# Performance work log

Hardware: AMD Instinct MI355X
Metric: run time of the kernel (lower is better)

The kernel has to match this reference:

```python
"""One inference step of a 1-layer hybrid streaming encoder (Hymba-style parallel head groups: GLA + HGRN2), with a Conformer-style macaron pair of half-step SwiGLU FFNs.

Layer (pre-RMSNorm, plain residual adds):
  x = x + 1/2 * SwiGLU1(RMSNorm(x))
  h = RMSNorm(x); p = h @ w_in (one combined projection, columns partitioned over the GLA and HGRN2 head groups)
  x = x + concat(GLA(p_gla), HGRN2(p_hgrn)) @ w_out
  x = x + 1/2 * SwiGLU2(RMSNorm(x))
then one final RMSNorm.
Both mixers are per-frame causal linear recurrences S_t = diag(a_t) S_{t-1} + k_t^T v_t, o_t = q_t S_t,
evaluated chunkwise (blocks of CHUNK frames for the first-chunk group, one block of DEC_SEQ frames for the later chunk).

Inputs:
  x_prompt   (BATCH, SEQ, D_MODEL)          first SEQ frames of BATCH new streams (no history)
  x_sample   (DEC_BATCH, DEC_SEQ, D_MODEL)  next frames of DEC_BATCH running streams
  state_gla  (DEPTH, DEC_BATCH, GLA_HEADS, GLA_DK, GLA_DV)       carried GLA matrix state
  state_hgrn (DEPTH, DEC_BATCH, HG_HEADS, HG_EXPAND, HG_HEAD_DIM) carried HGRN2 expanded state
  weights (stacked over DEPTH)
Outputs (tuple):
  y_prompt          (BATCH, SEQ, D_MODEL)
  y_sample          (DEC_BATCH, DEC_SEQ, D_MODEL)
  state_gla_prompt  (DEPTH, BATCH, GLA_HEADS, GLA_DK, GLA_DV)
  state_hgrn_prompt (DEPTH, BATCH, HG_HEADS, HG_EXPAND, HG_HEAD_DIM)
  state_gla_sample  (DEPTH, DEC_BATCH, GLA_HEADS, GLA_DK, GLA_DV)
  state_hgrn_sample (DEPTH, DEC_BATCH, HG_HEADS, HG_EXPAND, HG_HEAD_DIM)
"""
import jax, jax.numpy as jnp
from jax import lax

D_MODEL = 1024
BATCH = 4
SEQ = 8192
DEPTH = 1
DEC_BATCH = 8
DEC_SEQ = 32

CHUNK = 64
GLA_HEADS = 4
GLA_DK = 64
GLA_DV = 128
GLA_GATE_RANK = 16
GLA_GATE_NORM = 16.0
HG_HEADS = 4
HG_EXPAND = 128
HG_HEAD_DIM = 128
D_FF = 2816
EPS = 1e-6
D_IN = 2 * GLA_HEADS * GLA_DK + 2 * GLA_HEADS * GLA_DV + GLA_GATE_RANK + 2 * HG_HEADS * HG_EXPAND + 2 * HG_HEADS * HG_HEAD_DIM
D_MIX = GLA_HEADS * GLA_DV + HG_HEADS * HG_HEAD_DIM


def _split_indices():
    sizes = (GLA_HEADS * GLA_DK, GLA_HEADS * GLA_DK, GLA_HEADS * GLA_DV, GLA_HEADS * GLA_DV, GLA_GATE_RANK,
             HG_HEADS * HG_EXPAND, HG_HEADS * HG_EXPAND, HG_HEADS * HG_HEAD_DIM, HG_HEADS * HG_HEAD_DIM)
    idx, acc = [], 0
    for s in sizes[:-1]:
        acc += s
        idx.append(acc)
    return idx


def _rmsnorm(x, g):
    xf = x.astype(jnp.float32)
    y = xf * lax.rsqrt(jnp.mean(xf * xf, axis=-1, keepdims=True) + EPS) * g.astype(jnp.float32)
    return y.astype(x.dtype)


def _swiglu(h, w_gate, w_up, w_down):
    return (jax.nn.silu(h @ w_gate) * (h @ w_up)) @ w_down


def _gated_head_norm(o, g, gate):
    o = o * lax.rsqrt(jnp.mean(o * o, axis=-1, keepdims=True) + EPS) * g.astype(jnp.float32)
    return o * jax.nn.silu(gate.astype(jnp.float32))


def _chunked_gated_recurrence(q, k, v, log_a, s0, L):
    """Per-frame causal S_t = diag(exp(log_a_t)) S_{t-1} + k_t^T v_t, o_t = q_t S_t, in blocks of L frames.
    q,k,log_a: (B,T,H,dk); v: (B,T,H,dv); s0: (B,H,dk,dv). Returns o (B,T,H,dv) f32, S_T (B,H,dk,dv) f32."""
    B, T, H, dk = q.shape
    dv = v.shape[-1]
    N = T // L

    def to_blocks(a):
        return a.astype(jnp.float32).reshape(B, N, L, H, a.shape[-1]).transpose(1, 0, 3, 2, 4)

    causal = jnp.tril(jnp.ones((L, L), dtype=bool))[:, :, None]

    def step(S, blk):
        qc, kc, vc, gc = blk
        b = jnp.cumsum(gc, axis=-2)
        decay = jnp.exp(jnp.where(causal, b[..., :, None, :] - b[..., None, :, :], -jnp.inf))
        scores = jnp.einsum('bhid,bhijd,bhjd->bhij', qc, decay, kc)
        o = jnp.einsum('bhid,bhde->bhie', qc * jnp.exp(b), S) + jnp.einsum('bhij,bhje->bhie', scores, vc)
        b_last = b[..., -1:, :]
        S = S * jnp.exp(b_last[..., 0, :])[..., None] + jnp.einsum('bhjd,bhje->bhde', kc * jnp.exp(b_last - b), vc)
        return S, o

    S, o = lax.scan(step, s0.astype(jnp.float32), (to_blocks(q), to_blocks(k), to_blocks(v), to_blocks(log_a)))
    o = o.transpose(1, 0, 3, 2, 4).reshape(B, T, H, dv)
    return o, S


def _mixer(h, w_in, gla_gate_up, gla_gate_bias, gla_onorm, hg_onorm, lb, s_gla, s_hg, L):
    B, T, _ = h.shape
    proj = h @ w_in
    gq, gk, gv, gr, gd, hq, hf, hi, hgate = jnp.split(proj, _split_indices(), axis=-1)
    gla_log_a = jax.nn.log_sigmoid((gd @ gla_gate_up + gla_gate_bias).astype(jnp.float32)) / GLA_GATE_NORM
    q = gq.reshape(B, T, GLA_HEADS, GLA_DK) * (GLA_DK ** -0.5)
    k = gk.reshape(B, T, GLA_HEADS, GLA_DK)
    v = gv.reshape(B, T, GLA_HEADS, GLA_DV)
    o_gla, s_gla_new = _chunked_gated_recurrence(q, k, v, gla_log_a.reshape(B, T, GLA_HEADS, GLA_DK), s_gla, L)
    o_gla = _gated_head_norm(o_gla, gla_onorm, gr.reshape(B, T, GLA_HEADS, GLA_DV))
    z = hf.astype(jnp.float32).reshape(B, T, HG_HEADS, HG_EXPAND)
    lb = lb.reshape(HG_HEADS, HG_EXPAND)
    f = lb + (1.0 - lb) * jax.nn.sigmoid(z)
    hk = (1.0 - lb) * jax.nn.sigmoid(-z)
    hqs = jax.nn.silu(hq.astype(jnp.float32)).reshape(B, T, HG_HEADS, HG_EXPAND)
    hv = hi.reshape(B, T, HG_HEADS, HG_HEAD_DIM)
    o_hg, s_hg_new = _chunked_gated_recurrence(hqs, hk, hv, jnp.log(f), s_hg, L)
    o_hg = _gated_head_norm(o_hg, hg_onorm, hgate.reshape(B, T, HG_HEADS, HG_HEAD_DIM))
    o = jnp.concatenate([o_gla.reshape(B, T, -1), o_hg.reshape(B, T, -1)], axis=-1)
    return o.astype(h.dtype), s_gla_new, s_hg_new


def _trunk(x, s_gla, s_hg, L, params, lb_all):
    (norm_ffn1, ffn1_w_gate, ffn1_w_up, ffn1_w_down, norm_mix, w_in, gla_gate_up, gla_gate_bias,
     gla_onorm, hg_onorm, w_out, norm_ffn2, ffn2_w_gate, ffn2_w_up, ffn2_w_down, norm_final) = params
    new_gla, new_hg = [], []
    for l in range(DEPTH):
        x = x + 0.5 * _swiglu(_rmsnorm(x, norm_ffn1[l]), ffn1_w_gate[l], ffn1_w_up[l], ffn1_w_down[l])
        mix, sg, sh = _mixer(_rmsnorm(x, norm_mix[l]), w_in[l], gla_gate_up[l], gla_gate_bias[l],
                             gla_onorm[l], hg_onorm[l], lb_all[l], s_gla[l], s_hg[l], L)
        x = x + mix @ w_out[l]
        x = x + 0.5 * _swiglu(_rmsnorm(x, norm_ffn2[l]), ffn2_w_gate[l], ffn2_w_up[l], ffn2_w_down[l])
        new_gla.append(sg)
        new_hg.append(sh)
    return _rmsnorm(x, norm_final), jnp.stack(new_gla), jnp.stack(new_hg)


def setup_inputs(seed: int = 0) -> dict:
    key = jax.random.key(seed)
    ks = jax.random.split(key, 24)
    f32 = jnp.float32
    nrm = lambda k, shape, s: jax.random.normal(k, shape, f32) * s
    gain = lambda k, shape: 1.0 + 0.01 * jax.random.normal(k, shape, f32)
    return {
        "x_prompt": nrm(ks[0], (BATCH, SEQ, D_MODEL), 1.0),
        "x_sample": nrm(ks[1], (DEC_BATCH, DEC_SEQ, D_MODEL), 1.0),
        "state_gla": nrm(ks[2], (DEPTH, DEC_BATCH, GLA_HEADS, GLA_DK, GLA_DV), 1.0),
        "state_hgrn": nrm(ks[3], (DEPTH, DEC_BATCH, HG_HEADS, HG_EXPAND, HG_HEAD_DIM), 1.0),
        "norm_ffn1": gain(ks[4], (DEPTH, D_MODEL)),
        "ffn1_w_gate": nrm(ks[5], (DEPTH, D_MODEL, D_FF), D_MODEL ** -0.5),
        "ffn1_w_up": nrm(ks[6], (DEPTH, D_MODEL, D_FF), D_MODEL ** -0.5),
        "ffn1_w_down": nrm(ks[7], (DEPTH, D_FF, D_MODEL), D_FF ** -0.5),
        "norm_mix": gain(ks[8], (DEPTH, D_MODEL)),
        "w_in": nrm(ks[9], (DEPTH, D_MODEL, D_IN), D_MODEL ** -0.5),
        "gla_gate_up": nrm(ks[10], (DEPTH, GLA_GATE_RANK, GLA_HEADS * GLA_DK), GLA_GATE_RANK ** -0.5),
        "gla_gate_bias": nrm(ks[11], (DEPTH, GLA_HEADS * GLA_DK), 0.01),
        "gla_onorm": gain(ks[12], (DEPTH, GLA_DV)),
        "hg_lower_bound_logits": nrm(ks[13], (DEPTH + 1, HG_HEADS * HG_EXPAND), 0.1),
        "hg_onorm": gain(ks[14], (DEPTH, HG_HEAD_DIM)),
        "w_out": nrm(ks[15], (DEPTH, D_MIX, D_MODEL), D_MIX ** -0.5),
        "norm_ffn2": gain(ks[16], (DEPTH, D_MODEL)),
        "ffn2_w_gate": nrm(ks[17], (DEPTH, D_MODEL, D_FF), D_MODEL ** -0.5),
        "ffn2_w_up": nrm(ks[18], (DEPTH, D_MODEL, D_FF), D_MODEL ** -0.5),
        "ffn2_w_down": nrm(ks[19], (DEPTH, D_FF, D_MODEL), D_FF ** -0.5),
        "norm_final": gain(ks[20], (D_MODEL,)),
    }


def reference(x_prompt, x_sample, state_gla, state_hgrn, norm_ffn1, ffn1_w_gate, ffn1_w_up, ffn1_w_down,
              norm_mix, w_in, gla_gate_up, gla_gate_bias, gla_onorm, hg_lower_bound_logits, hg_onorm, w_out,
              norm_ffn2, ffn2_w_gate, ffn2_w_up, ffn2_w_down, norm_final):
    params = (norm_ffn1, ffn1_w_gate, ffn1_w_up, ffn1_w_down, norm_mix, w_in, gla_gate_up, gla_gate_bias,
              gla_onorm, hg_onorm, w_out, norm_ffn2, ffn2_w_gate, ffn2_w_up, ffn2_w_down, norm_final)
    lb_all = jnp.cumsum(jax.nn.softmax(hg_lower_bound_logits.astype(jnp.float32), axis=0), axis=0)
    Bp = x_prompt.shape[0]
    zero_gla = jnp.zeros((DEPTH, Bp, GLA_HEADS, GLA_DK, GLA_DV), jnp.float32)
    zero_hg = jnp.zeros((DEPTH, Bp, HG_HEADS, HG_EXPAND, HG_HEAD_DIM), jnp.float32)
    L_prompt = min(CHUNK, x_prompt.shape[1])
    y_prompt, gla_p, hg_p = _trunk(x_prompt, zero_gla, zero_hg, L_prompt, params, lb_all)
    y_sample, gla_s, hg_s = _trunk(x_sample, state_gla, state_hgrn, x_sample.shape[1], params, lb_all)
    sd_g, sd_h = state_gla.dtype, state_hgrn.dtype
    return (y_prompt, y_sample, gla_p.astype(sd_g), hg_p.astype(sd_h), gla_s.astype(sd_g), hg_s.astype(sd_h))
```

## Files before the change

### kernel.hip

```cpp
#include <hip/hip_runtime.h>
#include <hip/hip_cooperative_groups.h>
#include <cstdio>
#include <cstdint>
namespace cg = cooperative_groups;
namespace pg8 {
#define PG8_LAS __attribute__((address_space(3)))
typedef unsigned short bf16_t;
typedef short bf16x8 __attribute__((ext_vector_type(8)));
typedef float f32x4 __attribute__((ext_vector_type(4)));
typedef unsigned u32x4 __attribute__((ext_vector_type(4)));
constexpr int BM = 256, BK = 64, HALF = 128, HTB = HALF * BK * 2  , STAGE_BYTES = 8 * HTB, NXCD = 8, WGM = 8;

__host__ __device__ __forceinline__ int lds_byte(int r, int c) { const int st = (r >> 4) * 2 + (c >> 5), rr = r & 15, cc = c & 31, ob = rr * 64 + cc * 2; return st * 1024 + (ob ^ (((ob >> 9) & 1) << 5)); }
__host__ __device__ __forceinline__ void stage_rc(int b, int& R, int& C) { const int st = b / 1024, sb = b % 1024, swz = sb ^ (((sb >> 9) & 1) << 5); R = (st >> 1) * 16 + swz / 64; C = (st & 1) * 32 + (swz % 64) / 2; }
__host__ __device__ __forceinline__ int perm32(int rho) { const int n = rho >> 4, i = rho & 15; return 8 * (i >> 2) + 4 * n + (i & 3); }

struct Unit { int pm, pn; };
struct Gemm { const bf16_t* A; const bf16_t* Bt; int M, N, K; };

struct StaticOrder {
    int nM, nN, nwg, G, c;
    __host__ __device__ void init(int M, int N, int G_, int c_) { nM = M / BM; nN = N / BM; nwg = nM * nN; G = G_; c = c_; }
    __host__ __device__ bool next(int i, Unit& u) const {
        const long L = (long)i * G + c; if (L >= nwg) return false;
// ... 321 lines not shown
    if (seg == 0) { *(RLAS f32x2*)(lds + L::OFF_D + 8 * dp) = alast; *(RLAS f32x2*)(lds + L::OFF_E + 8 * dp) = aref; }
    REC_BAR();
    if (tid < DK) dtot *= *(RLAS float*)(lds + L::OFF_D + 4 * tid);
    f32x4 O[4];
    if (DO_OUT) {
        const int it = wave >> 1;
#pragma unroll
        for (int jj = 0; jj < 2; ++jj) {
            const int jt = 2 * (wave & 1) + jj; f32x4 acc = {0.f, 0.f, 0.f, 0.f};
            if (jt <= it) {
#pragma unroll
                for (int s = 0; s < L::NKS; ++s) {
                    const bf16x8 kf = *(RLAS bf16x8*)(lds + L::OFF_K + (16 * jt + r) * L::PK + (32 * s + 8 * g) * 2);
                    const bf16x8 qf = *(RLAS bf16x8*)(lds + L::OFF_Q + (16 * it + r) * L::PK + (32 * s + 8 * g) * 2);
                    acc = __builtin_amdgcn_mfma_f32_16x16x32_bf16(kf, qf, acc, 0, 0, 0);
                }
            }
            const int i = 16 * it + r, j = 16 * jt + 4 * g;
            u32x2 pw; pw.x = pkbf(j <= i ? acc[0] : 0.f, j + 1 <= i ? acc[1] : 0.f); pw.y = pkbf(j + 2 <= i ? acc[2] : 0.f, j + 3 <= i ? acc[3] : 0.f);
            *(RLAS u32x2*)(lds + L::OFF_P + i * L::PP + j * 2) = pw;
        }
#pragma unroll
        for (int m = 0; m < 4; ++m) O[m] = (f32x4){0.f, 0.f, 0.f, 0.f};
#pragma unroll
        for (int s = 0; s < L::NKS; ++s) {
            const f32x4 ea = *(RLAS f32x4*)(lds + L::OFF_E + (32 * s + 4 * g) * 4), eb = *(RLAS f32x4*)(lds + L::OFF_E + (32 * s + 16 + 4 * g) * 4);
            const f32x4 sa = S[2 * s] * ea, sb = S[2 * s + 1] * eb;
            u32x4 sp; sp.x = pkbf(sa[0], sa[1]); sp.y = pkbf(sa[2], sa[3]); sp.z = pkbf(sb[0], sb[1]); sp.w = pkbf(sb[2], sb[3]);
            const bf16x8 sf = __builtin_bit_cast(bf16x8, sp);
#pragma unroll
            for (int m = 0; m < 4; ++m) {
                const s16x4 qlo = *(RLAS s16x4*)(lds + L::OFF_Q + (16 * m + r) * L::PK + (32 * s + 4 * g) * 2), qhi = *(RLAS s16x4*)(lds + L::OFF_Q + (16 * m + r) * L::PK + (32 * s + 16 + 4 * g) * 2);
                const bf16x8 qf = __builtin_shufflevector(qlo, qhi, 0, 1, 2, 3, 4, 5, 6, 7);
                O[m] = __builtin_amdgcn_mfma_f32_16x16x32_bf16(qf, sf, O[m], 0, 0, 0);
            }
        }
        REC_BAR();
    }
    const bf16x8 vf0 = tr_frag(lds + L::OFF_V, L::PV, 0, e0, lane), vf1 = tr_frag(lds + L::OFF_V, L::PV, 32, e0, lane);
    if (DO_OUT) {
#pragma unroll
        for (int m = 0; m < 4; ++m) {
            const bf16x8 p0 = *(RLAS bf16x8*)(lds + L::OFF_P + (16 * m + r) * L::PP + (8 * g) * 2), p1 = *(RLAS bf16x8*)(lds + L::OFF_P + (16 * m + r) * L::PP + (32 + 8 * g) * 2);
            O[m] = __builtin_amdgcn_mfma_f32_16x16x32_bf16(p0, vf0, O[m], 0, 0, 0);
            O[m] = __builtin_amdgcn_mfma_f32_16x16x32_bf16(p1, vf1, O[m], 0, 0, 0);
        }
    }
#pragma unroll
    for (int dt = 0; dt < L::NDT; ++dt) {
        const f32x4 dv = *(RLAS f32x4*)(lds + L::OFF_D + (16 * dt + 4 * g) * 4);
        const bf16x8 k0 = tr_frag(lds + L::OFF_KH, L::PK, 0, 16 * dt, lane), k1 = tr_frag(lds + L::OFF_KH, L::PK, 32, 16 * dt, lane);
        f32x4 acc = S[dt] * dv;
        acc = __builtin_amdgcn_mfma_f32_16x16x32_bf16(k0, vf0, acc, 0, 0, 0);
        acc = __builtin_amdgcn_mfma_f32_16x16x32_bf16(k1, vf1, acc, 0, 0, 0);
        S[dt] = acc;
    }
    if (DO_OUT) {
#pragma unroll
        for (int m = 0; m < 4; ++m)
#pragma unroll
            for (int ii = 0; ii < 4; ++ii) *(RLAS float*)(lds + L::OFF_O + (16 * m + 4 * g + ii) * L::PO + (e0 + r) * 4) = O[m][ii];
        REC_BAR();
        const int orow = tid >> 3, oc = (tid & 7) * 16;
        f32x4 ov[4]; float ss = 0.f;
#pragma unroll
        for (int c = 0; c < 4; ++c) { ov[c] = *(RLAS f32x4*)(lds + L::OFF_O + orow * L::PO + (oc + 4 * c) * 4); ss += (ov[c][0] * ov[c][0] + ov[c][1] * ov[c][1]) + (ov[c][2] * ov[c][2] + ov[c][3] * ov[c][3]); }
        ss += __shfl_xor(ss, 1); ss += __shfl_xor(ss, 2); ss += __shfl_xor(ss, 4);
        const float rs = rsqrtf(ss * (1.0f / 128.0f) + R_EPS);
        if (orow < tvalid) {
            const size_t row = row0 + orow;
            const unsigned gw[8] = {w.g0.x, w.g0.y, w.g0.z, w.g0.w, w.g1.x, w.g1.y, w.g1.z, w.g1.w};
            unsigned ow[8];
#pragma unroll
            for (int c = 0; c < 8; ++c) {
                const float ga = bflo(gw[c]), gb = bfhi(gw[c]);
                const float oa = ov[c >> 1][(c & 1) * 2] * rs * io.onorm[oc + 2 * c] * (ga * __builtin_amdgcn_rcpf(1.f + __expf(-ga)));
                const float ob = ov[c >> 1][(c & 1) * 2 + 1] * rs * io.onorm[oc + 2 * c + 1] * (gb * __builtin_amdgcn_rcpf(1.f + __expf(-gb)));
                ow[c] = pkbf(oa, ob);
            }
            u32x4* op = (u32x4*)(io.MIX + row * DM + io.ooff + oc);
            op[0] = (u32x4){ow[0], ow[1], ow[2], ow[3]}; op[1] = (u32x4){ow[4], ow[5], ow[6], ow[7]};
        }
    } else {
        REC_BAR();
    }
}

template <int NDT> __device__ __forceinline__ void load_state(f32x4 (&S)[NDT], const float* mem) {
    const int tid_ = otid(), lane = tid_ & 63, wave = tid_ >> 6, r = lane & 15, g = lane >> 4;
#pragma unroll
    for (int dt = 0; dt < NDT; ++dt)
#pragma unroll
        for (int i = 0; i < 4; ++i) S[dt][i] = mem ? mem[(16 * dt + 4 * g + i) * 128 + 16 * wave + r] : 0.f;
}
template <int NDT> __device__ __forceinline__ void store_state(const f32x4 (&S)[NDT], float* mem) {
    const int tid_ = otid(), lane = tid_ & 63, wave = tid_ >> 6, r = lane & 15, g = lane >> 4;
#pragma unroll
    for (int dt = 0; dt < NDT; ++dt)
#pragma unroll
        for (int i = 0; i < 4; ++i) mem[(16 * dt + 4 * g + i) * 128 + 16 * wave + r] = S[dt][i];
}

struct RecArgs {
    const bf16* P; const float* GA; bf16* MIX; const float* lbl; const float* gla_onorm; const float* hg_onorm;
    const float* st_gla_in; const float* st_hg_in; float* ST; float* DT; float* out_sgp; float* out_shp; float* out_sgs; float* out_shs;
};
constexpr int SC_TOK = 256, NCH = SC_TOK / 64, NSC = 8192 / SC_TOK, ST_PER = 4 * 64 * 128 + 4 * 128 * 128, DT_PER = 4 * 64 + 4 * 128;

template <int DK, bool HG> __device__ __forceinline__ HeadIo make_io(const RecArgs& a, int h) {
    HeadIo io; io.P = a.P; io.GA = a.GA; io.MIX = a.MIX;
    if (HG) { io.qoff = 1536 + h * 128; io.koff = 2048 + h * 128; io.voff = 2560 + h * 128; io.goff = 3072 + h * 128; io.ooff = 512 + h * 128; io.gaoff = 0; io.onorm = a.hg_onorm;
        const int d = 2 * (otid() % (DK / 2)); const float l0 = a.lbl[h * 128 + d], l1 = a.lbl[512 + h * 128 + d], m0 = a.lbl[h * 128 + d + 1], m1 = a.lbl[512 + h * 128 + d + 1];
        io.lb0 = 1.0f / (1.0f + __expf(l1 - l0)); io.lb1 = 1.0f / (1.0f + __expf(m1 - m0)); }
    else { io.qoff = h * 64; io.koff = 256 + h * 64; io.voff = 512 + h * 128; io.goff = 1024 + h * 128; io.ooff = h * 128; io.gaoff = h * 64; io.onorm = a.gla_onorm; io.lb0 = 0.f; io.lb1 = 0.f; }
    return io;
}

template <int DK, bool HG> __device__ __forceinline__ void r1_unit(RLAS unsigned char* lds, const RecArgs& a, int seq, int sc, int h) {
    const HeadIo io = make_io<DK, HG>(a, h);
    f32x4 S[DK / 16]; load_state<DK / 16>(S, nullptr); float dtot = 1.f;
    const size_t rb = (size_t)seq * 8192 + sc * SC_TOK;
    Raw<DK, HG, false> cur, nxt; load_raw<DK, HG, false>(io, rb, 64, cur);
#pragma unroll 1
    for (int c = 0; c < NCH; ++c) { if (c + 1 < NCH) load_raw<DK, HG, false>(io, rb + (c + 1) * 64, 64, nxt); chunk<DK, HG, false>(lds, io, cur, rb + c * 64, 64, S, dtot); cur = nxt; }
    const size_t u = (size_t)seq * NSC + sc;
    store_state<DK / 16>(S, a.ST + u * ST_PER + (HG ? 32768 + h * 16384 : h * 8192));
    { const int t_ = otid(); if (t_ < DK) a.DT[u * DT_PER + (HG ? 256 + h * 128 : h * 64) + t_] = dtot; }
}
template <int DK, bool HG> __device__ __forceinline__ void r3_unit(RLAS unsigned char* lds, const RecArgs& a, int seq, int sc, int h) {
    const HeadIo io = make_io<DK, HG>(a, h);
    const size_t u = (size_t)seq * NSC + sc;
    f32x4 S[DK / 16]; load_state<DK / 16>(S, a.ST + u * ST_PER + (HG ? 32768 + h * 16384 : h * 8192)); float dtot = 1.f;
    const size_t rb = (size_t)seq * 8192 + sc * SC_TOK;
    Raw<DK, HG, true> cur, nxt; load_raw<DK, HG, true>(io, rb, 64, cur);
#pragma unroll 1
    for (int c = 0; c < NCH; ++c) { if (c + 1 < NCH) load_raw<DK, HG, true>(io, rb + (c + 1) * 64, 64, nxt); chunk<DK, HG, true>(lds, io, cur, rb + c * 64, 64, S, dtot); cur = nxt; }
    if (sc == NSC - 1) store_state<DK / 16>(S, (HG ? a.out_shp : a.out_sgp) + (size_t)(seq * 4 + h) * DK * 128);
}
template <int DK, bool HG> __device__ __forceinline__ void rs_unit(RLAS unsigned char* lds, const RecArgs& a, int seq, int h) {
    const HeadIo io = make_io<DK, HG>(a, h);
    f32x4 S[DK / 16]; load_state<DK / 16>(S, (HG ? a.st_hg_in : a.st_gla_in) + (size_t)(seq * 4 + h) * DK * 128); float dtot = 1.f;
    Raw<DK, HG, true> cur; load_raw<DK, HG, true>(io, (size_t)32768 + seq * 32, 32, cur);
    chunk<DK, HG, true>(lds, io, cur, (size_t)32768 + seq * 32, 32, S, dtot);
    store_state<DK / 16>(S, (HG ? a.out_shs : a.out_sgs) + (size_t)(seq * 4 + h) * DK * 128);
}
__device__ __forceinline__ void decode_unit(int u, int& scidx, int& head) { scidx = u >> 3; head = ((u & 7) + 4 * ((u >> 8) & 1)) & 7; }

__device__ __forceinline__ void phase_r1(RLAS unsigned char* lds, const RecArgs& a, int G, int bx) {
    for (int u = bx; u < 4 * NSC * 8; u += G) { int scidx, head; decode_unit(u, scidx, head); const int seq = scidx / NSC, sc = scidx % NSC;
        if (sc == NSC - 1) continue;
        if (head < 4) r1_unit<64, false>(lds, a, seq, sc, head); else r1_unit<128, true>(lds, a, seq, sc, head - 4); }
}
__device__ __forceinline__ void phase_r2(const RecArgs& a, int gtid, int NGT) {
    for (int idx = gtid; idx < 4 * ST_PER; idx += NGT) {
        const int seq = idx / ST_PER, off = idx % ST_PER; int dti;
        if (off < 32768) dti = (off / 8192) * 64 + (off % 8192) / 128; else { const int o2 = off - 32768; dti = 256 + (o2 / 16384) * 128 + (o2 % 16384) / 128; }
        float x = 0.f;
        for (int s0 = 0; s0 < NSC; s0 += 8) {
            float tmp[8], dd[8];
#pragma unroll
            for (int j = 0; j < 8; ++j) { const size_t u = (size_t)seq * NSC + s0 + j; const bool has = (s0 + j) < NSC - 1; tmp[j] = has ? a.ST[u * ST_PER + off] : 0.f; dd[j] = has ? a.DT[u * DT_PER + dti] : 0.f; }
#pragma unroll
            for (int j = 0; j < 8; ++j) { const size_t u = (size_t)seq * NSC + s0 + j; a.ST[u * ST_PER + off] = x; x = dd[j] * x + tmp[j]; }
        }
    }
}
__device__ __forceinline__ void phase_r3(RLAS unsigned char* lds, const RecArgs& a, int G, int bx) {
    for (int u = bx; u < 4 * NSC * 8; u += G) { int scidx, head; decode_unit(u, scidx, head); const int seq = scidx / NSC, sc = scidx % NSC;
        if (head < 4) r3_unit<64, false>(lds, a, seq, sc, head); else r3_unit<128, true>(lds, a, seq, sc, head - 4); }
    for (int u = bx; u < 64; u += G) { const int seq = u >> 3, head = u & 7;
        if (head < 4) rs_unit<64, false>(lds, a, seq, head); else rs_unit<128, true>(lds, a, seq, head - 4); }
}
}
namespace sg {
typedef unsigned short bf16;
typedef short bf16x8 __attribute__((ext_vector_type(8)));
typedef float f32x4 __attribute__((ext_vector_type(4)));
typedef unsigned u32x2 __attribute__((ext_vector_type(2)));
typedef unsigned u32x4 __attribute__((ext_vector_type(4)));
__device__ __forceinline__ int otid() { int t = threadIdx.x; asm volatile("" : "+v"(t)); return t; }
__device__ __forceinline__ unsigned pkbf(float lo, float hi) { return rec::pkbf(lo, hi); }
__device__ __forceinline__ float silu_f(float g) { return g * __builtin_amdgcn_rcpf(1.0f + __expf(-g)); }

constexpr int SPITCH = 272, WREG = 64 * SPITCH;
template <int NT, class Epi>
__device__ __forceinline__ void unit(__attribute__((address_space(3))) unsigned char* lds, const bf16* A, int K, const bf16* bt0, const bf16* bt1, const Epi& E) {
    typedef __attribute__((address_space(3))) unsigned char* lptr;
    const int tid = otid(), lane = tid & 63, wave = tid >> 6, r = lane & 15, g = lane >> 4;
    constexpr int NL = 8 + 4 * NT;
    const lptr img = lds + wave * WREG;
    const bf16* gp[NL];
#pragma unroll
    for (int j = 0; j < NL; ++j) { const int row = 4 * j + g;
        const bf16* base = (j < 8) ? A + (size_t)(32 * wave + row) * K : (j < 12 ? bt0 + (size_t)(row - 32) * K : bt1 + (size_t)(row - 48) * K);
        gp[j] = base + 8 * r; }
    const lptr wp = img + g * SPITCH + 16 * r;
    f32x4 acc[2][NT];
#pragma unroll
    for (int mt = 0; mt < 2; ++mt)
#pragma unroll
        for (int nt = 0; nt < NT; ++nt) acc[mt][nt] = (f32x4){0.f, 0.f, 0.f, 0.f};
    u32x4 st[NL];
    const int nb = K / 128;
#pragma unroll
    for (int j = 0; j < NL; ++j) st[j] = *(const u32x4*)(gp[j]);
#pragma unroll 1
    for (int b = 0; b < nb; ++b) {
#pragma unroll
        for (int j = 0; j < NL; ++j) *(__attribute__((address_space(3))) u32x4*)(wp + 4 * j * SPITCH) = st[j];
        if (b + 1 < nb) {
#pragma unroll
            for (int j = 0; j < NL; ++j) st[j] = *(const u32x4*)(gp[j] + (size_t)(b + 1) * 128);
        }
        asm volatile("s_waitcnt lgkmcnt(0)" ::: "memory");
#pragma unroll
        for (int u = 0; u < 4; ++u) {
            bf16x8 af[2], bfr[NT];
#pragma unroll
            for (int mt = 0; mt < 2; ++mt) af[mt] = *(const __attribute__((address_space(3))) bf16x8*)(img + (16 * mt + r) * SPITCH + (4 * u + g) * 16);
#pragma unroll
            for (int nt = 0; nt < NT; ++nt) bfr[nt] = *(const __attribute__((address_space(3))) bf16x8*)(img + (32 + 16 * nt + r) * SPITCH + (4 * u + g) * 16);
#pragma unroll
            for (int mt = 0; mt < 2; ++mt)
#pragma unroll
                for (int nt = 0; nt < NT; ++nt) acc[mt][nt] = __builtin_amdgcn_mfma_f32_16x16x32_bf16(bfr[nt], af[mt], acc[mt][nt], 0, 0, 0);
        }
        asm volatile("s_waitcnt lgkmcnt(0)" ::: "memory");
    }
    E(acc, wave, r, g);
}

struct EpiUpS {
    bf16* H; int ldh; const float* ssq; int hc0;
    __device__ __forceinline__ void operator()(const f32x4 (&acc)[2][2], int wave, int r, int g) const {
#pragma unroll
        for (int mt = 0; mt < 2; ++mt) { const int row = 32 * wave + 16 * mt + r; const float rs = rsqrtf(ssq[row] * (1.0f / 1024.0f) + 1e-6f);
            float h[4];
#pragma unroll
            for (int i = 0; i < 4; ++i) h[i] = silu_f(acc[mt][0][i] * rs) * (acc[mt][1][i] * rs);
            *(u32x2*)(H + (size_t)row * ldh + hc0 + 4 * g) = (u32x2){pkbf(h[0], h[1]), pkbf(h[2], h[3])}; }
    }
};
struct EpiResS {
    const float* xf; bf16* xb; float* ssq; float scale; int c0;
    __device__ __forceinline__ void operator()(const f32x4 (&acc)[2][1], int wave, int r, int g) const {
#pragma unroll
        for (int mt = 0; mt < 2; ++mt) { const int row = 32 * wave + 16 * mt + r; const size_t off = (size_t)row * 1024 + c0 + 4 * g; f32x4 res;
            if (xf) res = *(const f32x4*)(xf + off);
            else { const u32x2 rb = *(const u32x2*)(xb + off); res = (f32x4){__builtin_bit_cast(float, rb.x << 16), __builtin_bit_cast(float, rb.x & 0xffff0000u), __builtin_bit_cast(float, rb.y << 16), __builtin_bit_cast(float, rb.y & 0xffff0000u)}; }
            const f32x4 v = res + acc[mt][0] * scale;
            float s = (v[0] * v[0] + v[1] * v[1]) + (v[2] * v[2] + v[3] * v[3]);
            s += __shfl_xor(s, 16); s += __shfl_xor(s, 32);
            if (g == 0) __hip_atomic_fetch_add(ssq + row, s, __ATOMIC_RELAXED, __HIP_MEMORY_SCOPE_AGENT);
            *(u32x2*)(xb + off) = (u32x2){pkbf(v[0], v[1]), pkbf(v[2], v[3])}; }
    }
};
struct EpiWinS {
    bf16* P; float* GA; const float* ssq; const float* gbias; int c0;
    __device__ __forceinline__ void operator()(const f32x4 (&acc)[2][2], int wave, int r, int g) const {
        const int pn = c0 >> 8;
#pragma unroll
        for (int mt = 0; mt < 2; ++mt) { const int row = 32 * wave + 16 * mt + r; const float rs = rsqrtf(ssq[row] * (1.0f / 1024.0f) + 1e-6f);
#pragma unroll
            for (int nt = 0; nt < 2; ++nt) { const int col = c0 + 16 * nt + 4 * g; f32x4 v = acc[mt][nt] * rs;
                if (pn == 14) { const int tc = col & 255; f32x4 o;
#pragma unroll
                    for (int i = 0; i < 4; ++i) { const float x = v[i] + gbias[tc + i]; const float ls = fminf(x, 0.f) - __logf(1.0f + __expf(-fabsf(x))); o[i] = __expf(ls * 0.0625f); }
                    *(f32x4*)(GA + (size_t)row * 256 + tc) = o;
                } else {
                    if (pn == 0) v = v * 0.125f;
                    else if (pn == 6 || pn == 7) { v[0] = silu_f(v[0]); v[1] = silu_f(v[1]); v[2] = silu_f(v[2]); v[3] = silu_f(v[3]); }
                    *(u32x2*)(P + (size_t)row * 3584 + col) = (u32x2){pkbf(v[0], v[1]), pkbf(v[2], v[3])};
                } } }
    }
};
}
#define GAS __attribute__((address_space(1)))
#define LAS __attribute__((address_space(3)))
typedef unsigned short bf16;
typedef unsigned v4u __attribute__((ext_vector_type(4)));
typedef float f32x4 __attribute__((ext_vector_type(4)));
constexpr int NWAVES = 8;
constexpr int D = 1024, FF = 2816, MP = 32768, MS = 256, M = MP + MS, PW = 3584, NIN = 3840, DINSRC = 3600;
constexpr float EPS = 1e-6f;
constexpr size_t MiB = 1u << 20;
constexpr size_t WS_SSQ = 0, SSQ_STRIDE = (size_t)M * 4;
constexpr size_t WS_WGU1 = 1 * MiB, WS_WD1 = 12 * MiB, WS_WIN = 18 * MiB, WS_WO = 26 * MiB, WS_WGU2 = 28 * MiB, WS_WD2 = 39 * MiB;
constexpr size_t WS_XB = 45 * MiB, WS_MIX = 110 * MiB, WS_P = 175 * MiB, WS_HID = WS_P, WS_GA = 401 * MiB, WS_ST = 434 * MiB, WS_DT = 483 * MiB, WS_DUMMY = 484 * MiB, WS_END = 512 * MiB;
static_assert(WS_P + (size_t)M * PW * 2 <= WS_GA && WS_GA + (size_t)M * 256 * 4 <= WS_ST && WS_XB + (size_t)M * D * 2 <= WS_MIX && WS_MIX + (size_t)M * D * 2 <= WS_P, "ws map");
constexpr size_t O_Y = 0, O_SGP = (size_t)M * D, O_SHP = O_SGP + 4 * 4 * 64 * 128, O_SGS = O_SHP + 4 * 4 * 128 * 128, O_SHS = O_SGS + 8 * 4 * 64 * 128, O_END = O_SHS + 8 * 4 * 128 * 128;
constexpr int LDS_BYTES = 147456;

__device__ __forceinline__ unsigned f2bf(float f) { unsigned u = __builtin_bit_cast(unsigned, f); return (u + 0x7fffu + ((u >> 16) & 1u)) >> 16; }
__device__ __forceinline__ unsigned pk2(float lo, float hi) { return f2bf(lo) | (f2bf(hi) << 16); }
__device__ __forceinline__ float bf2f(bf16 b) { return __builtin_bit_cast(float, (unsigned)b << 16); }
#define LDS_WAIT() asm volatile("s_waitcnt lgkmcnt(0)" ::: "memory")

#ifndef DUPMASK
#define DUPMASK 0
#endif
struct Args { const float* in[21]; float* out; unsigned char* ws; int ph_lo, ph_hi, dup, pad; };
typedef const Args __attribute__((address_space(4))) CArgs;

__device__ __forceinline__ float wave_sum(float v) {
#pragma unroll
    for (int o = 1; o < 64; o <<= 1) v += __shfl_xor(v, o);
    return v;
}
__device__ __forceinline__ void tr_item(const float* W, int ldw, int src_col0, int k0, const float* gain, bf16* WT, int K, int dst_row0, LAS float* scr, int lane) {
    float w[32];
    const float* wp = W + (size_t)(k0 + (lane >> 5)) * ldw + src_col0 + (lane & 31);
#pragma unroll
    for (int i = 0; i < 32; ++i) w[i] = __builtin_nontemporal_load(wp + (size_t)(2 * i) * ldw);
    if (gain) {
#pragma unroll
        for (int i = 0; i < 32; ++i) w[i] *= gain[k0 + 2 * i + (lane >> 5)];
    }
#pragma unroll
    for (int i = 0; i < 32; ++i) scr[(2 * i + (lane >> 5)) * 33 + (lane & 31)] = w[i];
    LDS_WAIT(); asm volatile("" ::: "memory");
    const int c = lane & 7;
#pragma unroll
    for (int j = 0; j < 4; ++j) { const int n = (lane >> 3) + 8 * j; const LAS float* s = scr + (8 * c) * 33 + n;
        v4u o; o.x = pk2(s[0 * 33], s[1 * 33]); o.y = pk2(s[2 * 33], s[3 * 33]); o.z = pk2(s[4 * 33], s[5 * 33]); o.w = pk2(s[6 * 33], s[7 * 33]);
        *(v4u*)(WT + (size_t)(dst_row0 + n) * K + k0 + 8 * c) = o; }
    LDS_WAIT(); asm volatile("" ::: "memory");
}
__device__ __forceinline__ void weff_item(const float* Win, const float* up, int n0, int k0, const float* gain, bf16* WT, LAS float* scr, int lane) {
    float upr[16];
#pragma unroll
    for (int r = 0; r < 16; ++r) upr[r] = up[r * 256 + n0 + (lane & 31)];
#pragma unroll 4
    for (int i = 0; i < 32; ++i) { const int kk = 2 * i + (lane >> 5); const float* wr = Win + (size_t)(k0 + kk) * DINSRC + 1536; float s = 0.f;
#pragma unroll
        for (int r = 0; r < 16; ++r) s += wr[r] * upr[r];
        scr[kk * 33 + (lane & 31)] = s * gain[k0 + kk]; }
    LDS_WAIT(); asm volatile("" ::: "memory");
    const int c = lane & 7;
#pragma unroll
    for (int j = 0; j < 4; ++j) { const int n = (lane >> 3) + 8 * j; const LAS float* s = scr + (8 * c) * 33 + n;
        v4u o; o.x = pk2(s[0 * 33], s[1 * 33]); o.y = pk2(s[2 * 33], s[3 * 33]); o.z = pk2(s[4 * 33], s[5 * 33]); o.w = pk2(s[6 * 33], s[7 * 33]);
        *(v4u*)(WT + (size_t)(3584 + n0 + n) * 1024 + k0 + 8 * c) = o; }
    LDS_WAIT(); asm volatile("" ::: "memory");
}
__device__ __forceinline__ void gu_item(int r, const float* wg, const float* wu, const float* gain, bf16* WT, LAS float* scr, int lane) {
    const int kb = r / 176, nb = r % 176, dst = 32 * nb, tile = dst >> 8, j = dst & 255;
    const float* W = (j < 128) ? wg : wu; const int src = tile * 128 + (j & 127);
    tr_item(W, FF, src, 64 * kb, gain, WT, D, dst, scr, lane);
}

__device__ __forceinline__ int opaque_tid() { int t = threadIdx.x; asm volatile("" : "+v"(t)); return t; }
__device__ __forceinline__ void p0_prologue(CArgs& a, LAS unsigned char* lds, int G, int bx) {
    const int tid = opaque_tid(), lane = tid & 63, wave = __builtin_amdgcn_readfirstlane(tid >> 6);
    const int gw = bx * NWAVES + wave, NGW = G * NWAVES, gtid = bx * (NWAVES * 64) + tid, NGT = G * NWAVES * 64;
    LAS float* scr = (LAS float*)(lds + wave * 16384);
    unsigned char* ws = a.ws;
    constexpr int I_GU = 16 * 176, I_D = 44 * 32, I_IN = 16 * 112, I_EFF = 16 * 8, I_O = 16 * 32;
    constexpr int NITEMS = 2 * I_GU + 2 * I_D + I_IN + I_EFF + I_O;
    for (int it = gw; it < NITEMS; it += NGW) {
        int r = it; asm volatile("" : "+s"(ws));
        if (r < I_GU) { gu_item(r, a.in[5], a.in[6], a.in[4], (bf16*)(ws + WS_WGU1), scr, lane); continue; } r -= I_GU;
        if (r < I_D) { tr_item(a.in[7], D, 32 * (r % 32), 64 * (r / 32), nullptr, (bf16*)(ws + WS_WD1), FF, 32 * (r % 32), scr, lane); continue; } r -= I_D;
        if (r < I_IN) { const int kb = r / 112, nb = r % 112, dst = 32 * nb, src = dst < 1536 ? dst : dst + 16;
            tr_item(a.in[9], DINSRC, src, 64 * kb, a.in[8], (bf16*)(ws + WS_WIN), D, dst, scr, lane); continue; } r -= I_IN;
        if (r < I_EFF) { weff_item(a.in[9], a.in[10], 32 * (r % 8), 64 * (r / 8), a.in[8], (bf16*)(ws + WS_WIN), scr, lane); continue; } r -= I_EFF;
        if (r < I_O) { tr_item(a.in[15], D, 32 * (r % 32), 64 * (r / 32), nullptr, (bf16*)(ws + WS_WO), D, 32 * (r % 32), scr, lane); continue; } r -= I_O;
        if (r < I_GU) { gu_item(r, a.in[17], a.in[18], a.in[16], (bf16*)(ws + WS_WGU2), scr, lane); continue; } r -= I_GU;
        tr_item(a.in[19], D, 32 * (r % 32), 64 * (r / 32), nullptr, (bf16*)(ws + WS_WD2), FF, 32 * (r % 32), scr, lane);
    }
    float* ssq1 = (float*)(ws + WS_SSQ); bf16* XB = (bf16*)(ws + WS_XB);
    for (int m0 = 2 * gw; m0 < M; m0 += 2 * NGW) {
        f32x4 v[2][4]; float s[2];
#pragma unroll
        for (int h = 0; h < 2; ++h) { const int m = m0 + h;
            const float* xrow = (m < MP) ? a.in[0] + (size_t)m * D : a.in[1] + (size_t)(m - MP) * D;
            const f32x4* xr = (const f32x4*)xrow + lane;
#pragma unroll
            for (int j = 0; j < 4; ++j) v[h][j] = __builtin_nontemporal_load(xr + 64 * j); }
#pragma unroll
        for (int h = 0; h < 2; ++h) { const int m = m0 + h; float ss = 0.f;
#pragma unroll
            for (int j = 0; j < 4; ++j) ss += (v[h][j].x * v[h][j].x + v[h][j].y * v[h][j].y) + (v[h][j].z * v[h][j].z + v[h][j].w * v[h][j].w);
            s[h] = wave_sum(ss);
            unsigned long long* o8 = (unsigned long long*)(XB + (size_t)m * D) + lane;
#pragma unroll
            for (int j = 0; j < 4; ++j) o8[64 * j] = (unsigned long long)pk2(v[h][j].x, v[h][j].y) | ((unsigned long long)pk2(v[h][j].z, v[h][j].w) << 32);
            if (lane == 0) ssq1[m] = s[h]; }
    }
    for (int i = gtid; i < 3 * M; i += NGT) ssq1[M + i] = 0.f;
}

__device__ __forceinline__ void p8_final(CArgs& a, int G, int bx) {
    const int tid = opaque_tid(), lane = tid & 63, wave = __builtin_amdgcn_readfirstlane(tid >> 6);
    const int gw = bx * NWAVES + wave, NGW = G * NWAVES;
    const float* ssq4 = (const float*)(a.ws + WS_SSQ) + 3 * (size_t)M; const bf16* XB = (const bf16*)(a.ws + WS_XB);
    const f32x4* g = (const f32x4*)a.in[20] + 2 * lane;
    f32x4 gv[2][2];
#pragma unroll
    for (int j = 0; j < 2; ++j) { gv[j][0] = g[128 * j]; gv[j][1] = g[128 * j + 1]; }
    for (int m0 = 2 * gw; m0 < M; m0 += 2 * NGW) {
        v4u xv[2][2];
#pragma unroll
        for (int h = 0; h < 2; ++h)
#pragma unroll
            for (int j = 0; j < 2; ++j) xv[h][j] = __builtin_nontemporal_load((const v4u*)(XB + (size_t)(m0 + h) * D) + lane + 64 * j);
#pragma unroll
        for (int h = 0; h < 2; ++h) { const float rs = rsqrtf(ssq4[m0 + h] * (1.0f / 1024.0f) + EPS); f32x4* yr = (f32x4*)(a.out + (size_t)(m0 + h) * D) + 2 * lane;
#pragma unroll
            for (int j = 0; j < 2; ++j) { const v4u x = xv[h][j];
                const f32x4 lo = {__builtin_bit_cast(float, x.x << 16), __builtin_bit_cast(float, x.x & 0xffff0000u), __builtin_bit_cast(float, x.y << 16), __builtin_bit_cast(float, x.y & 0xffff0000u)};
                const f32x4 hi = {__builtin_bit_cast(float, x.z << 16), __builtin_bit_cast(float, x.z & 0xffff0000u), __builtin_bit_cast(float, x.w << 16), __builtin_bit_cast(float, x.w & 0xffff0000u)};
                __builtin_nontemporal_store(lo * rs * gv[j][0], yr + 128 * j); __builtin_nontemporal_store(hi * rs * gv[j][1], yr + 128 * j + 1); } }
    }
}

__device__ __forceinline__ CArgs& kargs() { CArgs* p = (CArgs*)__builtin_amdgcn_kernarg_segment_ptr(); asm volatile("" : "+s"(p)); return *p; }
__global__ void __launch_bounds__(NWAVES * 64, 2) mega_fwd(Args args_unused) {
    extern __shared__ __attribute__((aligned(16))) unsigned char lds_raw[];
    cg::grid_group grid = cg::this_grid();
    LAS unsigned char* lds = (LAS unsigned char*)lds_raw;
    const int G = gridDim.x, bx = blockIdx.x;
    const int lo = kargs().ph_lo, hi = kargs().ph_hi, dup = kargs().dup;
#define IN(k) (lo <= (k) && (k) < hi)
#define BOTH(k) (IN(k) && IN((k) + 1))
#define GRID_BAR() grid.sync()
#define REP(k) for (int rep_ = ((dup >> (k)) & 1); rep_ >= 0; --rep_)
#define SSQ(a, i) ((float*)((a).ws + WS_SSQ) + (size_t)(i) * M)

    if (IN(0)) REP(0) { p0_prologue(kargs(), lds, G, bx); if (BOTH(0)) GRID_BAR(); }
    if (IN(1)) REP(1) {
        CArgs& a = kargs(); unsigned char* ws = a.ws;
        pg8::Gemm g{(const bf16*)(ws + WS_XB), (const bf16*)(ws + WS_WGU1), MP, 2 * FF, D}; pg8::StaticOrder S; S.init(MP, 2 * FF, G, bx);
        pg8::EpiUp E{(bf16*)(ws + WS_HID), FF, SSQ(a, 0)};
        pg8::gemm_phase<pg8::EpiUp, pg8::StaticOrder, true, true>(lds, g, S, E);
        for (int u = bx; u < FF / 16; u += G) { const int hc0 = 16 * u; const bf16* W = (const bf16*)(ws + WS_WGU1) + (size_t)((hc0 >> 7) * 256 + (hc0 & 127)) * D;
            sg::EpiUpS Es{(bf16*)(ws + WS_HID) + (size_t)MP * FF, FF, SSQ(a, 0) + MP, hc0}; sg::unit<2>(lds, (const bf16*)(ws + WS_XB) + (size_t)MP * D, D, W, W + (size_t)128 * D, Es); }
        if (BOTH(1)) GRID_BAR();
    }
    if (IN(2)) REP(2) {
        CArgs& a = kargs(); unsigned char* ws = a.ws;
        pg8::Gemm g{(const bf16*)(ws + WS_HID), (const bf16*)(ws + WS_WD1), MP, D, FF}; pg8::StaticOrder S; S.init(MP, D, G, bx);
        pg8::EpiRes E{a.in[0], a.in[1], MP / 256, (bf16*)(ws + WS_XB), rep_ ? (float*)(ws + WS_DUMMY) : SSQ(a, 1), rep_ ? 0.f : 0.5f};
        pg8::gemm_phase<pg8::EpiRes, pg8::StaticOrder, true, true>(lds, g, S, E);
        for (int u = bx; u < D / 16; u += G) { const int c0 = 16 * u; const bf16* W = (const bf16*)(ws + WS_WD1) + (size_t)c0 * FF;
            sg::EpiResS Es{a.in[1], (bf16*)(ws + WS_XB) + (size_t)MP * D, (rep_ ? (float*)(ws + WS_DUMMY) : SSQ(a, 1)) + MP, rep_ ? 0.f : 0.5f, c0}; sg::unit<1>(lds, (const bf16*)(ws + WS_HID) + (size_t)MP * FF, FF, W, W, Es); }
        if (BOTH(2)) GRID_BAR();
    }
    if (IN(3)) REP(3) {
        CArgs& a = kargs(); unsigned char* ws = a.ws;
        pg8::Gemm g{(const bf16*)(ws + WS_XB), (const bf16*)(ws + WS_WIN), MP, NIN, D}; pg8::StaticOrder S; S.init(MP, NIN, G, bx);
        pg8::EpiWin E{(bf16*)(ws + WS_P), (float*)(ws + WS_GA), SSQ(a, 1), a.in[11]};
        pg8::gemm_phase<pg8::EpiWin, pg8::StaticOrder, true, true>(lds, g, S, E);
        for (int u = (bx + G / 2) % G; u < NIN / 32; u += G) { const int c0 = 32 * u; const bf16* W = (const bf16*)(ws + WS_WIN) + (size_t)c0 * D;
            sg::EpiWinS Es{(bf16*)(ws + WS_P) + (size_t)MP * PW, (float*)(ws + WS_GA) + (size_t)MP * 256, SSQ(a, 1) + MP, a.in[11], c0}; sg::unit<2>(lds, (const bf16*)(ws + WS_XB) + (size_t)MP * D, D, W, W + (size_t)16 * D, Es); }
        if (BOTH(3)) GRID_BAR();
    }
#define MAKE_RA(a) rec::RecArgs ra{(const bf16*)((a).ws + WS_P), (const float*)((a).ws + WS_GA), (bf16*)((a).ws + WS_MIX), (a).in[13], (a).in[12], (a).in[14], (a).in[2], (a).in[3], \
                        (float*)((a).ws + WS_ST), (float*)((a).ws + WS_DT), (a).out + O_SGP, (a).out + O_SHP, (a).out + O_SGS, (a).out + O_SHS}
    if (IN(4)) REP(4) { CArgs& a = kargs(); MAKE_RA(a); rec::phase_r1(lds, ra, G, bx); if (BOTH(4)) GRID_BAR(); }
    if (IN(5)) { CArgs& a = kargs(); MAKE_RA(a); rec::phase_r2(ra, bx * (NWAVES * 64) + opaque_tid(), G * NWAVES * 64); if (BOTH(5)) GRID_BAR(); }
    if (IN(6)) REP(6) { CArgs& a = kargs(); MAKE_RA(a); rec::phase_r3(lds, ra, G, bx); if (BOTH(6)) GRID_BAR(); }
    if (IN(7)) REP(7) {
        CArgs& a = kargs(); unsigned char* ws = a.ws;
        pg8::Gemm g{(const bf16*)(ws + WS_MIX), (const bf16*)(ws + WS_WO), MP, D, D}; pg8::StaticOrder S; S.init(MP, D, G, bx);
        pg8::EpiRes E{nullptr, nullptr, 1 << 30, (bf16*)(ws + WS_XB), rep_ ? (float*)(ws + WS_DUMMY) : SSQ(a, 2), rep_ ? 0.f : 1.0f};
        pg8::gemm_phase<pg8::EpiRes, pg8::StaticOrder, true, true>(lds, g, S, E);
        for (int u = bx; u < D / 16; u += G) { const int c0 = 16 * u; const bf16* W = (const bf16*)(ws + WS_WO) + (size_t)c0 * D;
            sg::EpiResS Es{nullptr, (bf16*)(ws + WS_XB) + (size_t)MP * D, (rep_ ? (float*)(ws + WS_DUMMY) : SSQ(a, 2)) + MP, rep_ ? 0.f : 1.0f, c0}; sg::unit<1>(lds, (const bf16*)(ws + WS_MIX) + (size_t)MP * D, D, W, W, Es); }
        if (BOTH(7)) GRID_BAR();
    }
    if (IN(8)) REP(8) {
        CArgs& a = kargs(); unsigned char* ws = a.ws;
        pg8::Gemm g{(const bf16*)(ws + WS_XB), (const bf16*)(ws + WS_WGU2), MP, 2 * FF, D}; pg8::StaticOrder S; S.init(MP, 2 * FF, G, bx);
        pg8::EpiUp E{(bf16*)(ws + WS_HID), FF, SSQ(a, 2)};
        pg8::gemm_phase<pg8::EpiUp, pg8::StaticOrder, true, true>(lds, g, S, E);
        for (int u = bx; u < FF / 16; u += G) { const int hc0 = 16 * u; const bf16* W = (const bf16*)(ws + WS_WGU2) + (size_t)((hc0 >> 7) * 256 + (hc0 & 127)) * D;
            sg::EpiUpS Es{(bf16*)(ws + WS_HID) + (size_t)MP * FF, FF, SSQ(a, 2) + MP, hc0}; sg::unit<2>(lds, (const bf16*)(ws + WS_XB) + (size_t)MP * D, D, W, W + (size_t)128 * D, Es); }
        if (BOTH(8)) GRID_BAR();
    }
    if (IN(9)) REP(9) {
        CArgs& a = kargs(); unsigned char* ws = a.ws;
        pg8::Gemm g{(const bf16*)(ws + WS_HID), (const bf16*)(ws + WS_WD2), MP, D, FF}; pg8::StaticOrder S; S.init(MP, D, G, bx);
        pg8::EpiRes E{nullptr, nullptr, 1 << 30, (bf16*)(ws + WS_XB), rep_ ? (float*)(ws + WS_DUMMY) : SSQ(a, 3), rep_ ? 0.f : 0.5f};
        pg8::gemm_phase<pg8::EpiRes, pg8::StaticOrder, true, true>(lds, g, S, E);
        for (int u = bx; u < D / 16; u += G) { const int c0 = 16 * u; const bf16* W = (const bf16*)(ws + WS_WD2) + (size_t)c0 * FF;
            sg::EpiResS Es{nullptr, (bf16*)(ws + WS_XB) + (size_t)MP * D, (rep_ ? (float*)(ws + WS_DUMMY) : SSQ(a, 3)) + MP, rep_ ? 0.f : 0.5f, c0}; sg::unit<1>(lds, (const bf16*)(ws + WS_HID) + (size_t)MP * FF, FF, W, W, Es); }
        if (BOTH(9)) GRID_BAR();
    }
    if (IN(10)) p8_final(kargs(), G, bx);
#undef IN
#undef BOTH
}

extern "C" void kernel_launch(void* const* d_in, const int* in_sizes, int n_in, void* d_out, int out_size, void* d_ws, size_t ws_size, hipStream_t stream) {
    static int grid = 0;
    if (grid == 0) {
        if (n_in != 21 || out_size != (int)O_END || ws_size < WS_END) { fprintf(stderr, "kernel_launch: unexpected sizes n_in %d out %d ws %zu\n", n_in, out_size, ws_size); grid = -1; return; }
        int dev = 0, cus = 0, per_cu = 0;
        (void)hipGetDevice(&dev); (void)hipDeviceGetAttribute(&cus, hipDeviceAttributeMultiprocessorCount, dev);
        if (hipFuncSetAttribute((const void*)mega_fwd, hipFuncAttributeMaxDynamicSharedMemorySize, LDS_BYTES) != hipSuccess) { fprintf(stderr, "hipFuncSetAttribute failed\n"); grid = -1; return; }
        if (hipOccupancyMaxActiveBlocksPerMultiprocessor(&per_cu, (const void*)mega_fwd, NWAVES * 64, LDS_BYTES) != hipSuccess || per_cu < 1) { fprintf(stderr, "occupancy query: %d\n", per_cu); per_cu = 1; }
        (void)hipGetLastError();
        grid = cus * per_cu;
    }
    if (grid < 0) return;
    Args a{};
    for (int i = 0; i < 21; ++i) a.in[i] = (const float*)d_in[i];
    a.out = (float*)d_out; a.ws = (unsigned char*)d_ws;
    a.ph_lo = 0; a.ph_hi = 11; a.dup = DUPMASK;
    void* kargs[] = {&a};
    hipError_t e = hipLaunchCooperativeKernel((const void*)mega_fwd, dim3(grid), dim3(NWAVES * 64), kargs, LDS_BYTES, stream);
    if (e != hipSuccess) fprintf(stderr, "cooperative launch failed: %s (grid %d)\n", hipGetErrorString(e), grid);
}
```

Measured before the change: 1.926 ms.

## Replace grid.sync with hierarchical per-XCD atomic barrier and vectorize state scan

Swaps the cooperative-groups grid barrier for a two-level barrier: blocks first count arrivals on their own XCD, then one leader per XCD meets at a top-level counter, and the release is broadcast per XCD. The aim is to cut the cost of the many grid-wide syncs between phases, since most atomic traffic stays within one XCD. The carried-state prefix scan in phase_r2 is also rewritten to work on float4 per thread, with the chunk loop fully unrolled. This adds a memset before each launch, a spin timeout escape, and the risk of subtle memory-ordering or correctness bugs in the hand-written barrier.

```diff
diff --git a/kernel.hip b/kernel.hip
--- a/kernel.hip
+++ b/kernel.hip
@@ -497,17 +497,16 @@
         if (head < 4) r1_unit<64, false>(lds, a, seq, sc, head); else r1_unit<128, true>(lds, a, seq, sc, head - 4); }
 }
 __device__ __forceinline__ void phase_r2(const RecArgs& a, int gtid, int NGT) {
-    for (int idx = gtid; idx < 4 * ST_PER; idx += NGT) {
-        const int seq = idx / ST_PER, off = idx % ST_PER; int dti;
+    for (int idx = gtid; idx < ST_PER; idx += NGT) {
+        const int seq = idx / (ST_PER / 4), off = (idx % (ST_PER / 4)) * 4; int dti;
         if (off < 32768) dti = (off / 8192) * 64 + (off % 8192) / 128; else { const int o2 = off - 32768; dti = 256 + (o2 / 16384) * 128 + (o2 % 16384) / 128; }
-        float x = 0.f;
-        for (int s0 = 0; s0 < NSC; s0 += 8) {
-            float tmp[8], dd[8];
-#pragma unroll
-            for (int j = 0; j < 8; ++j) { const size_t u = (size_t)seq * NSC + s0 + j; const bool has = (s0 + j) < NSC - 1; tmp[j] = has ? a.ST[u * ST_PER + off] : 0.f; dd[j] = has ? a.DT[u * DT_PER + dti] : 0.f; }
-#pragma unroll
-            for (int j = 0; j < 8; ++j) { const size_t u = (size_t)seq * NSC + s0 + j; a.ST[u * ST_PER + off] = x; x = dd[j] * x + tmp[j]; }
-        }
+        float* st = a.ST + (size_t)seq * NSC * ST_PER + off; const float* dt = a.DT + (size_t)seq * NSC * DT_PER + dti;
+        f32x4 t[NSC - 1]; float dd[NSC - 1];
+#pragma unroll
+        for (int s = 0; s < NSC - 1; ++s) { t[s] = *(const f32x4*)(st + (size_t)s * ST_PER); dd[s] = dt[(size_t)s * DT_PER]; }
+        f32x4 x = {0.f, 0.f, 0.f, 0.f};
+#pragma unroll
+        for (int s = 0; s < NSC; ++s) { *(f32x4*)(st + (size_t)s * ST_PER) = x; if (s < NSC - 1) x = x * dd[s] + t[s]; }
     }
 }
 __device__ __forceinline__ void phase_r3(RLAS unsigned char* lds, const RecArgs& a, int G, int bx) {
@@ -630,6 +629,8 @@
 constexpr float EPS = 1e-6f;
 constexpr size_t MiB = 1u << 20;
 constexpr size_t WS_SSQ = 0, SSQ_STRIDE = (size_t)M * 4;
+constexpr size_t WS_BAR = 768 * 1024, BAR_BYTES = 16384;
+constexpr int MISC_OFF = 147456 - 64;
 constexpr size_t WS_WGU1 = 1 * MiB, WS_WD1 = 12 * MiB, WS_WIN = 18 * MiB, WS_WO = 26 * MiB, WS_WGU2 = 28 * MiB, WS_WD2 = 39 * MiB;
 constexpr size_t WS_XB = 45 * MiB, WS_MIX = 110 * MiB, WS_P = 175 * MiB, WS_HID = WS_P, WS_GA = 401 * MiB, WS_ST = 434 * MiB, WS_DT = 483 * MiB, WS_DUMMY = 484 * MiB, WS_END = 512 * MiB;
 static_assert(WS_P + (size_t)M * PW * 2 <= WS_GA && WS_GA + (size_t)M * 256 * 4 <= WS_ST && WS_XB + (size_t)M * D * 2 <= WS_MIX && WS_MIX + (size_t)M * D * 2 <= WS_P, "ws map");
@@ -640,6 +641,74 @@
 __device__ __forceinline__ unsigned pk2(float lo, float hi) { return f2bf(lo) | (f2bf(hi) << 16); }
 __device__ __forceinline__ float bf2f(bf16 b) { return __builtin_bit_cast(float, (unsigned)b << 16); }
 #define LDS_WAIT() asm volatile("s_waitcnt lgkmcnt(0)" ::: "memory")
+
+#define XB_TMO      128
+#define XB_XCNT(j)  (256  + 64 * (j))
+#define XB_XSUB(j)  (1280 + 64 * (j))
+#define XB_XGEN(j)  (2304 + 64 * (j))
+#define XB_TOP      3328
+#define XB_TOPGEN   3392
+#define XCD_BAR_WORDS 3456
+#define XB_SPIN_CAP (1u << 18)
+
+__device__ __forceinline__ unsigned xb_ld(unsigned* p)              { return __hip_atomic_load(p, __ATOMIC_RELAXED, __HIP_MEMORY_SCOPE_AGENT); }
+__device__ __forceinline__ unsigned xb_add(unsigned* p, unsigned v) { return __hip_atomic_fetch_add(p, v, __ATOMIC_RELAXED, __HIP_MEMORY_SCOPE_AGENT); }
+__device__ __forceinline__ unsigned xb_xcc_id() { return (unsigned)__builtin_amdgcn_s_getreg((3 << 11) | 20) & 0xFu; }
+#define XB_SPIN(cond, bar) do { unsigned _sp = 0; while (cond) { __builtin_amdgcn_s_sleep(1); \
+    if ((++_sp & 255u) == 0u) { if (xb_ld(&(bar)[XB_TMO])) break; if (_sp > XB_SPIN_CAP) { atomicAdd(&(bar)[XB_TMO], 1u); break; } } } } while (0)
+
+struct XcdBarrier {
+    unsigned* bar; unsigned x;
+    volatile LAS unsigned* st;
+};
+
+__device__ __forceinline__ XcdBarrier xcd_barrier_post(unsigned* bar, volatile LAS unsigned* st) {
+    XcdBarrier b; b.bar = bar; b.x = xb_xcc_id(); b.st = st;
+    if (threadIdx.x == 0) (void)xb_add(&bar[XB_XCNT(b.x)], 1u);
+    return b;
+}
+__device__ __forceinline__ void xcd_barrier_complete(unsigned* bar, unsigned x, unsigned& nloc, unsigned& nx) {
+    const unsigned G = gridDim.x * gridDim.y * gridDim.z;
+    unsigned sum, cnt, mine, sp = 0u;
+    for (;;) {
+        sum = 0u; cnt = 0u; mine = 0u;
+#pragma unroll
+        for (unsigned j = 0; j < 16; ++j) { const unsigned c = xb_ld(&bar[XB_XCNT(j)]); sum += c; cnt += (c > 0u) ? 1u : 0u; mine = (j == x) ? c : mine; }
+        if (sum == G) break;
+        __builtin_amdgcn_s_sleep(1);
+        if ((++sp & 255u) == 0u) { if (xb_ld(&bar[XB_TMO])) break; if (sp > XB_SPIN_CAP) { atomicAdd(&bar[XB_TMO], 1u); break; } }
+    }
+    nloc = mine > 0u ? mine : 1u; nx = cnt > 0u ? cnt : 1u;
+}
+
+__device__ __forceinline__ void xcd_barrier(const XcdBarrier& b) {
+    asm volatile("s_waitcnt vmcnt(0)" ::: "memory");
+    __syncthreads();
+    if (threadIdx.x == 0) {
+        unsigned* bar = b.bar;
+        __builtin_amdgcn_s_waitcnt(0);
+        unsigned nloc = b.st[0], nx = b.st[1];
+        if (nloc == 0u) { xcd_barrier_complete(bar, b.x, nloc, nx); b.st[0] = nloc; b.st[1] = nx; }
+        const unsigned old = xb_add(&bar[XB_XSUB(b.x)], 1u);
+        const unsigned gen = old / nloc;
+        if (old + 1u == (gen + 1u) * nloc) {
+            __builtin_amdgcn_fence(__ATOMIC_RELEASE, "agent");
+            asm volatile("s_waitcnt vmcnt(0)" ::: "memory");
+            const unsigned og = xb_add(&bar[XB_TOP], 1u);
+            const unsigned tg = og / nx;
+            if (og + 1u == (tg + 1u) * nx) xb_add(&bar[XB_TOPGEN], 1u);
+            else XB_SPIN(xb_ld(&bar[XB_TOPGEN]) == tg, bar);
+            __builtin_amdgcn_fence(__ATOMIC_ACQUIRE, "agent");
+            xb_add(&bar[XB_XGEN(b.x)], 1u);
+            asm volatile("s_waitcnt vmcnt(0)" ::: "memory");
+        } else {
+            XB_SPIN(xb_ld(&bar[XB_XGEN(b.x)]) == gen, bar);
+            __builtin_amdgcn_fence(__ATOMIC_ACQUIRE, "agent");
+            asm volatile("s_waitcnt vmcnt(0)" ::: "memory");
+        }
+    }
+    __syncthreads();
+}
 
 #ifndef DUPMASK
 #define DUPMASK 0
@@ -766,9 +835,14 @@
     LAS unsigned char* lds = (LAS unsigned char*)lds_raw;
     const int G = gridDim.x, bx = blockIdx.x;
     const int lo = kargs().ph_lo, hi = kargs().ph_hi, dup = kargs().dup;
+    volatile LAS unsigned* misc = (volatile LAS unsigned*)(lds + MISC_OFF);
+    if (threadIdx.x < 16) misc[threadIdx.x] = 0u;
+    __syncthreads();
+    XcdBarrier xbar = xcd_barrier_post((unsigned*)(kargs().ws + WS_BAR), misc);
+    if (lo == 0) grid.sync();
 #define IN(k) (lo <= (k) && (k) < hi)
 #define BOTH(k) (IN(k) && IN((k) + 1))
-#define GRID_BAR() grid.sync()
+#define GRID_BAR() xcd_barrier(xbar)
 #define REP(k) for (int rep_ = ((dup >> (k)) & 1); rep_ >= 0; --rep_)
 #define SSQ(a, i) ((float*)((a).ws + WS_SSQ) + (size_t)(i) * M)
 
@@ -833,6 +907,7 @@
         if (BOTH(9)) GRID_BAR();
     }
     if (IN(10)) p8_final(kargs(), G, bx);
+    if (dup & 2048) for (int i = 0; i < 20; ++i) GRID_BAR();
 #undef IN
 #undef BOTH
 }
@@ -853,6 +928,7 @@
     for (int i = 0; i < 21; ++i) a.in[i] = (const float*)d_in[i];
     a.out = (float*)d_out; a.ws = (unsigned char*)d_ws;
     a.ph_lo = 0; a.ph_hi = 11; a.dup = DUPMASK;
+    if (hipMemsetAsync((char*)d_ws + WS_BAR, 0, BAR_BYTES, stream) != hipSuccess) { fprintf(stderr, "kernel_launch: memset of the barrier words failed\n"); return; }
     void* kargs[] = {&a};
     hipError_t e = hipLaunchCooperativeKernel((const void*)mega_fwd, dim3(grid), dim3(NWAVES * 64), kargs, LDS_BYTES, stream);
     if (e != hipSuccess) fprintf(stderr, "cooperative launch failed: %s (grid %d)\n", hipGetErrorString(e), grid);
```

After: 1.714 ms. 1.12x faster.
